# Kernel optimization log

Hardware: AMD Instinct MI355X
Metric: run time of the kernel (lower is better)

## Reference

```python
import jax, jax.numpy as jnp
from jax import lax
import numpy as np

D_MODEL = 1024
BATCH = 8
SEQ = 8192
DEPTH = 2
DEC_BATCH = 16
DEC_SEQ = 4096

GRID_W = 64
N_BRANCH = 3

NA_HEADS = 8
NA_HEAD_DIM = 64
NA_WIDTH = NA_HEADS * NA_HEAD_DIM
NA_WIN_ROWS = 8
NA_WIN_COLS = 16
NA_COL_BLOCK = 16
NA_KEY_COLS = 2 * NA_COL_BLOCK
NA_RPB_ROWS = 2 * NA_WIN_ROWS - 1
NA_RPB_COLS = 2 * NA_WIN_COLS - 1

MLA_HEADS = 8
MLA_NOPE = 64
MLA_ROPE = 32
MLA_QK = MLA_NOPE + MLA_ROPE
MLA_V = 64
MLA_WIDTH = MLA_HEADS * MLA_V
MLA_Q_RANK = 256
MLA_KV_RANK = 128
MLA_Q_BLOCK = 128
ROPE_THETA = 10000.0

RW_HEADS = 8
RW_HEAD_DIM = 64
RW_WIDTH = RW_HEADS * RW_HEAD_DIM
RW_DECAY_RANK = 64
RW_A_RANK = 64
RW_G_RANK = 128
RW_LN_EPS = 64e-5
RW_IN = 3 * RW_WIDTH + 2 * RW_DECAY_RANK + 2 * RW_A_RANK + RW_G_RANK
RW_SPLITS = (RW_WIDTH, 2 * RW_WIDTH, 3 * RW_WIDTH, 3 * RW_WIDTH + 2 * RW_DECAY_RANK, 3 * RW_WIDTH + 2 * RW_DECAY_RANK + 2 * RW_A_RANK)

D_FF = ((8 * D_MODEL // 3 + 255) // 256) * 256

IN_SIZES = (NA_WIDTH, NA_WIDTH, NA_WIDTH, MLA_Q_RANK, MLA_KV_RANK, MLA_ROPE, RW_IN, N_BRANCH * D_MODEL)
D_IN = sum(IN_SIZES)
IN_SPLITS = tuple(int(s) for s in np.cumsum(IN_SIZES)[:-1])
NORM_EPS = 1e-6


def rms_norm(x, g):
    xf = x.astype(jnp.float32)
    y = xf * lax.rsqrt(jnp.mean(xf * xf, axis=-1, keepdims=True) + NORM_EPS)
    return (y * g.astype(jnp.float32)).astype(x.dtype)


def axial_rope(seq_len):
    t = jnp.arange(seq_len, dtype=jnp.int32)
    row = (t // GRID_W).astype(jnp.float32)
    col = (t % GRID_W).astype(jnp.float32)
    n_freq = MLA_ROPE // 4
    inv_freq = ROPE_THETA ** (-jnp.arange(n_freq, dtype=jnp.float32) / n_freq)
    ang = jnp.concatenate([row[:, None] * inv_freq, col[:, None] * inv_freq], axis=-1)
    return jnp.cos(ang), jnp.sin(ang)


def apply_rope(x, cos, sin):
    half = x.shape[-1] // 2
    xf = x.astype(jnp.float32)
    x1, x2 = xf[..., :half], xf[..., half:]
    c = cos[None, :, None, :]
    s = sin[None, :, None, :]
    return jnp.concatenate([x1 * c - x2 * s, x1 * s + x2 * c], axis=-1).astype(x.dtype)


def neighbourhood_attention(q, k, v, rpb):
    b, L, h, dh = q.shape
    rows = L // GRID_W
    wr = min(NA_WIN_ROWS, rows)
    ncb = GRID_W // NA_COL_BLOCK
    qg = q.reshape(b, rows, ncb, NA_COL_BLOCK, h, dh)
    kg = k.reshape(b, rows, GRID_W, h, dh)
    vg = v.reshape(b, rows, GRID_W, h, dh)
    j = np.arange(ncb)
    kc_start = np.clip(j * NA_COL_BLOCK - NA_WIN_COLS // 2, 0, GRID_W - NA_KEY_COLS)
    key_cols = kc_start[:, None] + np.arange(NA_KEY_COLS)[None, :]
    q_cols = j[:, None] * NA_COL_BLOCK + np.arange(NA_COL_BLOCK)[None, :]
    win_start = np.clip(q_cols - NA_WIN_COLS // 2, 0, GRID_W - NA_WIN_COLS)
    kc = key_cols[:, None, :]
    col_ok = (kc >= win_start[:, :, None]) & (kc < win_start[:, :, None] + NA_WIN_COLS)
    dc_idx = np.clip(kc - q_cols[:, :, None] + NA_WIN_COLS - 1, 0, NA_RPB_COLS - 1)
    col_bias = rpb.astype(jnp.float32)[:, :, dc_idx]
    col_mask = jnp.asarray(col_ok)[None, None, :, :, None, :]
    scale = dh ** -0.5

    def one_row(r):
        rs = jnp.clip(r - wr // 2, 0, rows - wr)
        k_rows = lax.dynamic_slice_in_dim(kg, rs, wr, axis=1)
        v_rows = lax.dynamic_slice_in_dim(vg, rs, wr, axis=1)
        k_blk = k_rows[:, :, key_cols]
        v_blk = v_rows[:, :, key_cols]
        q_row = lax.dynamic_index_in_dim(qg, r, axis=1, keepdims=False)
        s = jnp.einsum('bjqhd,bwjkhd->bhjqwk', q_row, k_blk, preferred_element_type=jnp.float32) * scale
        dr_idx = rs + jnp.arange(wr) - r + NA_WIN_ROWS - 1
        bias = jnp.transpose(jnp.take(col_bias, dr_idx, axis=1), (0, 2, 3, 1, 4))
        s = jnp.where(col_mask, s + bias[None], -jnp.inf)
        p = jax.nn.softmax(s.reshape(b, h, ncb, NA_COL_BLOCK, wr * NA_KEY_COLS), axis=-1)
        p = p.reshape(s.shape).astype(v.dtype)
        o = jnp.einsum('bhjqwk,bwjkhd->bjqhd', p, v_blk)
        return o.reshape(b, GRID_W, h * dh)

    out = lax.map(one_row, jnp.arange(rows))
    return jnp.transpose(out, (1, 0, 2, 3)).reshape(b, L, h * dh)


def mla_attention(cq, ckv, kr, cq_norm, ckv_norm, w_uq, w_ukv, q_norm, k_norm, cos, sin):
    b, L, _ = cq.shape
    q = (rms_norm(cq, cq_norm) @ w_uq).reshape(b, L, MLA_HEADS, MLA_QK)
    kv = (rms_norm(ckv, ckv_norm) @ w_ukv).reshape(b, L, MLA_HEADS, MLA_NOPE + MLA_V)
    k_nope, v = kv[..., :MLA_NOPE], kv[..., MLA_NOPE:]
    k = jnp.concatenate([k_nope, jnp.broadcast_to(kr[:, :, None, :], (b, L, MLA_HEADS, MLA_ROPE))], axis=-1)
    q = rms_norm(q, q_norm)
    k = rms_norm(k, k_norm)
    q = jnp.concatenate([q[..., :MLA_NOPE], apply_rope(q[..., MLA_NOPE:], cos, sin)], axis=-1)
    k = jnp.concatenate([k[..., :MLA_NOPE], apply_rope(k[..., MLA_NOPE:], cos, sin)], axis=-1)
    nblk = L // MLA_Q_BLOCK
    qb = jnp.transpose(q.reshape(b, nblk, MLA_Q_BLOCK, MLA_HEADS, MLA_QK), (1, 0, 2, 3, 4))
    scale = MLA_QK ** -0.5

    def one_block(qi):
        s = jnp.einsum('bqhd,bkhd->bhqk', qi, k, preferred_element_type=jnp.float32) * scale
        p = jax.nn.softmax(s, axis=-1).astype(v.dtype)
        return jnp.einsum('bhqk,bkhd->bqhd', p, v)

    o = lax.map(one_block, qb)
    return jnp.transpose(o, (1, 0, 2, 3, 4)).reshape(b, L, MLA_WIDTH)


def centred_shift(p):
    prev = jnp.pad(p[:, :-1], ((0, 0), (1, 0), (0, 0)))
    nxt = jnp.pad(p[:, 1:], ((0, 0), (0, 1), (0, 0)))
    return 0.5 * (prev + nxt)


def to_heads(t):
    return t.reshape(t.shape[:-1] + (RW_HEADS, RW_HEAD_DIM))


def rwkv7_scan(r, w, k, v, kk, a, reverse):
    b, L, h, n = r.shape

    def step(S, inp):
        r_t, w_t, k_t, v_t, kk_t, a_t = inp
        s_kk = jnp.einsum('bhvk,bhk->bhv', S, kk_t)
        S = S * w_t[:, :, None, :] - s_kk[..., None] * (kk_t * a_t)[:, :, None, :] + v_t[..., None] * k_t[:, :, None, :]
        return S, jnp.einsum('bhvk,bhk->bhv', S, r_t)

    xs = tuple(jnp.moveaxis(t, 1, 0) for t in (r, w, k, v, kk, a))
    s0 = jnp.zeros((b, h, n, n), jnp.float32)
    _, ys = lax.scan(step, s0, xs, reverse=reverse)
    return jnp.moveaxis(ys, 0, 1)


def rwkv7_mix(p, mu, w0, w_up, a0, a_up, g_up, k_k, k_a, r_k, ln_w, ln_b):
    f32 = jnp.float32
    b, L, _ = p.shape
    p = p.astype(f32)
    p = p + mu.astype(f32) * (centred_shift(p) - p)
    r, k, v, wd, ad, gd = jnp.split(p, RW_SPLITS, axis=-1)
    wd = jnp.tanh(wd).reshape(b, L, 2, RW_DECAY_RANK)
    ad = ad.reshape(b, L, 2, RW_A_RANK)
    w_raw = w0.astype(f32) + jnp.einsum('bldr,drc->bldc', wd, w_up.astype(f32))
    decay = jnp.exp(-jnp.exp(-jax.nn.softplus(-w_raw) - 0.5))
    a = jax.nn.sigmoid(a0.astype(f32) + jnp.einsum('bldr,drc->bldc', ad, a_up.astype(f32)))
    g = jax.nn.sigmoid(gd) @ g_up.astype(f32)
    kk = to_heads(k * k_k.astype(f32))
    kk = kk * lax.rsqrt(jnp.sum(kk * kk, axis=-1, keepdims=True) + 1e-12)
    kd = k[:, :, None, :] * (1.0 + (a - 1.0) * k_a.astype(f32))
    rh, vh = to_heads(r), to_heads(v)
    y = (rwkv7_scan(rh, to_heads(decay[:, :, 0]), to_heads(kd[:, :, 0]), vh, kk, to_heads(a[:, :, 0]), False)
         + rwkv7_scan(rh, to_heads(decay[:, :, 1]), to_heads(kd[:, :, 1]), vh, kk, to_heads(a[:, :, 1]), True))
    mean = jnp.mean(y, axis=-1, keepdims=True)
    var = jnp.mean(jnp.square(y - mean), axis=-1, keepdims=True)
    y = ((y - mean) * lax.rsqrt(var + RW_LN_EPS)).reshape(b, L, RW_WIDTH) * ln_w.astype(f32) + ln_b.astype(f32)
    bonus = jnp.sum(rh[:, :, None] * to_heads(kd) * r_k.astype(f32), axis=(2, -1))
    y = y + (bonus[..., None] * vh).reshape(b, L, RW_WIDTH)
    return y * g


def encoder_trunk(x, norm1_g, w_in, b_gate, na_q_norm, na_k_norm, na_rpb, na_proj,
                  mla_cq_norm, mla_ckv_norm, mla_w_uq, mla_w_ukv, mla_q_norm, mla_k_norm, mla_proj,
                  rw_mu, rw_w0, rw_w_up, rw_a0, rw_a_up, rw_g_up, rw_k_k, rw_k_a, rw_r_k, rw_ln_w, rw_ln_b, rw_proj,
                  w_out, norm2_g, ffn_w_gate, ffn_w_up, ffn_w_down):
    b, L, d = x.shape
    cos, sin = axial_rope(L)
    for l in range(DEPTH):
        h = rms_norm(x, norm1_g[l])
        proj = h @ w_in[l]
        qa, ka, va, cq, ckv, kr, rw_cols, gate_in = jnp.split(proj, IN_SPLITS, axis=-1)
        qa = rms_norm(qa.reshape(b, L, NA_HEADS, NA_HEAD_DIM), na_q_norm[l])
        ka = rms_norm(ka.reshape(b, L, NA_HEADS, NA_HEAD_DIM), na_k_norm[l])
        va = va.reshape(b, L, NA_HEADS, NA_HEAD_DIM)
        y_a = neighbourhood_attention(qa, ka, va, na_rpb[l]) @ na_proj[l]
        y_b = mla_attention(cq, ckv, kr, mla_cq_norm[l], mla_ckv_norm[l], mla_w_uq[l], mla_w_ukv[l],
                            mla_q_norm[l], mla_k_norm[l], cos, sin) @ mla_proj[l]
        y_c = rwkv7_mix(rw_cols, rw_mu[l], rw_w0[l], rw_w_up[l], rw_a0[l], rw_a_up[l], rw_g_up[l],
                        rw_k_k[l], rw_k_a[l], rw_r_k[l], rw_ln_w[l], rw_ln_b[l]).astype(x.dtype) @ rw_proj[l]
        gates = jax.nn.sigmoid((gate_in + b_gate[l]).astype(jnp.float32)).astype(x.dtype).reshape(b, L, N_BRANCH, d)
        mixed = gates[:, :, 0] * y_a + gates[:, :, 1] * y_b + gates[:, :, 2] * y_c
        x = x + mixed @ w_out[l]
        h2 = rms_norm(x, norm2_g[l])
        x = x + (jax.nn.silu(h2 @ ffn_w_gate[l]) * (h2 @ ffn_w_up[l])) @ ffn_w_down[l]
    return x


def setup_inputs(seed: int = 0) -> dict:
    key = jax.random.key(seed)
    ks = iter(jax.random.split(key, 48))

    def nrm(shape, scale):
        return scale * jax.random.normal(next(ks), shape, dtype=jnp.float32)

    def gain(shape):
# ... rest of the reference not shown
```

## Files before the change

kernel.hip:

```cpp
#include <hip/hip_runtime.h>
#include <hip/hip_cooperative_groups.h>
#include <cstdio>
#include <cstdint>
namespace cg = cooperative_groups;
namespace pg8 {
#define PG8_LAS __attribute__((address_space(3)))
typedef unsigned short bf16_t;
typedef short bf16x8 __attribute__((ext_vector_type(8)));
typedef float f32x4 __attribute__((ext_vector_type(4)));
typedef unsigned u32x4 __attribute__((ext_vector_type(4)));
constexpr int BM = 256, BK = 64, HALF = 128, HTB = HALF * BK * 2  , STAGE_BYTES = 8 * HTB, NXCD = 8, WGM = 8;

__host__ __device__ __forceinline__ int lds_byte(int r, int c) { const int st = (r >> 4) * 2 + (c >> 5), rr = r & 15, cc = c & 31, ob = rr * 64 + cc * 2; return st * 1024 + (ob ^ (((ob >> 9) & 1) << 5)); }
__host__ __device__ __forceinline__ void stage_rc(int b, int& R, int& C) { const int st = b / 1024, sb = b % 1024, swz = sb ^ (((sb >> 9) & 1) << 5); R = (st >> 1) * 16 + swz / 64; C = (st & 1) * 32 + (swz % 64) / 2; }
__host__ __device__ __forceinline__ int perm32(int rho) { const int n = rho >> 4, i = rho & 15; return 8 * (i >> 2) + 4 * n + (i & 3); }

struct Unit { int pm, pn; };
struct Gemm { const bf16_t* A; const bf16_t* Bt; int M, N, K; };

struct StaticOrder {
    int nM, nN, nwg, G, c;
    __host__ __device__ void init(int M, int N, int G_, int c_) { nM = M / BM; nN = N / BM; nwg = nM * nN; G = G_; c = c_; }
    __host__ __device__ bool next(int i, Unit& u) const {
        const long L = (long)i * G + c; if (L >= nwg) return false;
        int wgid = (int)L; { const int q = nwg / NXCD, r = nwg % NXCD, xcd = wgid % NXCD, off = wgid / NXCD; wgid = (xcd < r ? xcd * (q + 1) : r * (q + 1) + (xcd - r) * q) + off; }
        const int nig = WGM * nN, gid = wgid / nig, fm = gid * WGM, gsz = (nM - fm) < WGM ? (nM - fm) : WGM;
        u.pm = fm + ((wgid % nig) % gsz); u.pn = (wgid % nig) / gsz; return true;
    }
    __device__ __forceinline__ void a_ready(const Unit&) const {}
    __device__ __forceinline__ void done(const Unit&) const {}
};

__device__ __forceinline__ unsigned cvt_pk_bf16(float lo, float hi) { unsigned r; asm volatile("v_cvt_pk_bf16_f32 %0, %1, %2" : "=v"(r) : "v"(lo), "v"(hi)); return r; }
typedef float f32x2 __attribute__((ext_vector_type(2)));
}
namespace pg8 {
template <class Epi, class Sched, bool ALIGN_EPI = false, bool SP2 = false>
__device__ __forceinline__ void gemm_phase(PG8_LAS unsigned char* lds, const Gemm g, const Sched& S, const Epi& E) {
    int tid_l = threadIdx.x; asm volatile("" : "+v"(tid_l)); const int tid = tid_l, wid = __builtin_amdgcn_readfirstlane(tid >> 6), lane = tid & 63, wr = wid >> 2, wc = wid & 3, fr = lane & 15, fq = lane >> 4;
    const int K = g.K, nt = K / BK;
    unsigned voffA[2], voffB[2];
#pragma unroll
    for (int i = 0; i < 2; ++i) { int R, C; stage_rc(tid * 16 + i * 8192, R, C); const int Rb = Epi::PERM ? ((R & ~31) + perm32(R & 31)) : R;
        voffA[i] = (unsigned)(R * K + C) * 2u; voffB[i] = (unsigned)(Rb * K + C) * 2u; }
    const size_t kstep = (size_t)(BK * 2);
    const size_t hstep = (size_t)HALF * K * 2;
    const size_t tstep = 2 * hstep;
    const unsigned ldsw = (unsigned)wid * 1024u;
    const int aoff = lds_byte(wr * 64 + fr, fq * 8), boff = lds_byte(wc * 32 + fr, fq * 8);
#define PG8_SA(b, h) (((b) * 2 + (h)) * HTB)
#define PG8_SB(b, h) ((4 + (b) * 2 + (h)) * HTB)
#define PG8_STAGE(bufoff, gbase, voff) do { _Pragma("unroll") for (int _i = 0; _i < 2; ++_i) \
        __builtin_amdgcn_global_load_lds((const unsigned*)((const char*)(gbase) + (voff)[_i]), (PG8_LAS unsigned*)(lds + (bufoff) + ldsw + _i * 8192), 16, 0, 0); } while (0)
#define PG8_LDA(dst, b, h) do { _Pragma("unroll") for (int m = 0; m < 4; ++m) _Pragma("unroll") for (int k = 0; k < 2; ++k) dst[m][k] = *(const PG8_LAS bf16x8*)(lds + PG8_SA(b, h) + aoff + m * 2048 + k * 1024); } while (0)
#define PG8_LDB(dst, b, h) do { _Pragma("unroll") for (int n = 0; n < 2; ++n) _Pragma("unroll") for (int k = 0; k < 2; ++k) dst[n][k] = *(const PG8_LAS bf16x8*)(lds + PG8_SB(b, h) + boff + n * 2048 + k * 1024); } while (0)
#define PG8_MMA(ai, bj, At, Bt) do { __builtin_amdgcn_s_setprio(1); _Pragma("unroll") for (int m = 0; m < 4; ++m) _Pragma("unroll") for (int n = 0; n < 2; ++n) _Pragma("unroll") for (int k = 0; k < 2; ++k) \
        acc[ai][bj][m][n] = __builtin_amdgcn_mfma_f32_16x16x32_bf16(Bt[n][k], At[m][k], acc[ai][bj][m][n], 0, 0, 0); __builtin_amdgcn_s_setprio(0); } while (0)
#define PG8_WAIT_V(n) asm volatile("s_waitcnt vmcnt(" #n ")" ::: "memory")
#define PG8_WAIT_L(n) asm volatile("s_waitcnt lgkmcnt(" #n ")" ::: "memory")
#define PG8_BAR __builtin_amdgcn_s_barrier()
#define PG8_SCHED __builtin_amdgcn_sched_barrier(0)
    Unit cur, nxt; int ui = 0;
    if (!S.next(0, cur)) return;
    f32x4 acc[2][2][4][2];
#pragma unroll
    for (int a = 0; a < 2; ++a)
#pragma unroll
        for (int b = 0; b < 2; ++b)
#pragma unroll
            for (int m = 0; m < 4; ++m)
#pragma unroll
                for (int n = 0; n < 2; ++n) acc[a][b][m][n] = (f32x4){0.f, 0.f, 0.f, 0.f};
    bf16x8 At[4][2], B0[2][2], B1[2][2];
    const char* cA = (const char*)g.A + (size_t)cur.pm * tstep; const char* cB = (const char*)g.Bt + (size_t)cur.pn * tstep;
    S.a_ready(cur);
    if constexpr (SP2) {
        PG8_STAGE(PG8_SB(0, 0), cB, voffB); PG8_STAGE(PG8_SB(0, 1), cB + hstep, voffB); PG8_STAGE(PG8_SA(0, 0), cA, voffA); PG8_STAGE(PG8_SA(0, 1), cA + hstep, voffA);
        if (wr == 1) PG8_BAR;
        PG8_WAIT_V(2); PG8_BAR;
        PG8_STAGE(PG8_SB(1, 0), cB + kstep, voffB); PG8_STAGE(PG8_SA(1, 0), cA + kstep, voffA); PG8_STAGE(PG8_SB(1, 1), cB + hstep + kstep, voffB);
        PG8_WAIT_V(6); PG8_BAR;
    } else {
        PG8_STAGE(PG8_SB(0, 0), cB, voffB); PG8_STAGE(PG8_SA(0, 0), cA, voffA); PG8_STAGE(PG8_SB(0, 1), cB + hstep, voffB); PG8_STAGE(PG8_SA(0, 1), cA + hstep, voffA);
        if (wr == 1) PG8_BAR;
        PG8_WAIT_V(4); PG8_BAR;
        PG8_STAGE(PG8_SB(1, 0), cB + kstep, voffB); PG8_STAGE(PG8_SA(1, 0), cA + kstep, voffA); PG8_STAGE(PG8_SB(1, 1), cB + hstep + kstep, voffB);
        PG8_WAIT_V(6); PG8_BAR;
    }
    for (;;) {
        const bool has_next = S.next(ui + 1, nxt);
        const char* nA = has_next ? (const char*)g.A + (size_t)nxt.pm * tstep : cA; const char* nB = has_next ? (const char*)g.Bt + (size_t)nxt.pn * tstep : cB;
        for (int t = 0; t < nt; t += 2) {
            const bool last = (t == nt - 2);
            const char* a1 = cA + (size_t)(t + 1) * kstep;
            const char* a2 = last ? nA : cA + (size_t)(t + 2) * kstep; const char* b2 = last ? nB : cB + (size_t)(t + 2) * kstep;
            const char* a3 = a2 + kstep; const char* b3 = b2 + kstep;
            if (last && has_next) S.a_ready(nxt);
            if constexpr (SP2) {
            PG8_LDB(B0, 0, 0); PG8_LDB(B1, 0, 1); PG8_SCHED; PG8_LDA(At, 0, 0); PG8_STAGE(PG8_SA(1, 1), a1 + hstep, voffA);
            PG8_WAIT_V(8); PG8_WAIT_L(0); PG8_BAR; PG8_MMA(0, 0, At, B0); PG8_MMA(0, 1, At, B1); PG8_BAR; PG8_SCHED;
            PG8_LDA(At, 0, 1); PG8_STAGE(PG8_SB(0, 0), b2, voffB); PG8_STAGE(PG8_SB(0, 1), b2 + hstep, voffB); PG8_STAGE(PG8_SA(0, 0), a2, voffA);
            PG8_WAIT_V(8); PG8_WAIT_L(0); PG8_BAR; PG8_MMA(1, 0, At, B0); PG8_MMA(1, 1, At, B1); PG8_BAR; PG8_SCHED;
            PG8_LDB(B0, 1, 0); PG8_LDB(B1, 1, 1); PG8_SCHED; PG8_LDA(At, 1, 0); PG8_STAGE(PG8_SA(0, 1), a2 + hstep, voffA);
            PG8_WAIT_V(8); PG8_WAIT_L(0); PG8_BAR; PG8_MMA(0, 0, At, B0); PG8_MMA(0, 1, At, B1); PG8_BAR; PG8_SCHED;
            PG8_LDA(At, 1, 1); PG8_STAGE(PG8_SB(1, 0), b3, voffB); PG8_STAGE(PG8_SB(1, 1), b3 + hstep, voffB); PG8_STAGE(PG8_SA(1, 0), a3, voffA);
            PG8_WAIT_V(8); PG8_WAIT_L(0); PG8_BAR; PG8_MMA(1, 0, At, B0); PG8_MMA(1, 1, At, B1); PG8_BAR; PG8_SCHED;
            } else {
            PG8_LDB(B0, 0, 0); PG8_SCHED; PG8_LDA(At, 0, 0); PG8_STAGE(PG8_SA(1, 1), a1 + hstep, voffA);
            PG8_WAIT_L(8); PG8_BAR; PG8_WAIT_L(0); PG8_MMA(0, 0, At, B0); PG8_BAR; PG8_SCHED;
            PG8_LDB(B1, 0, 1); PG8_STAGE(PG8_SB(0, 0), b2, voffB);
            PG8_BAR; PG8_WAIT_L(0); PG8_MMA(0, 1, At, B1); PG8_BAR;
            PG8_LDA(At, 0, 1); PG8_STAGE(PG8_SA(0, 0), a2, voffA);
            PG8_BAR; PG8_WAIT_L(0); PG8_MMA(1, 0, At, B0); PG8_BAR; PG8_SCHED;
            PG8_STAGE(PG8_SB(0, 1), b2 + hstep, voffB);
            PG8_WAIT_V(6); PG8_BAR; PG8_MMA(1, 1, At, B1); PG8_BAR;
            PG8_LDB(B0, 1, 0); PG8_SCHED; PG8_LDA(At, 1, 0); PG8_STAGE(PG8_SA(0, 1), a2 + hstep, voffA);
            PG8_WAIT_L(8); PG8_BAR; PG8_WAIT_L(0); PG8_MMA(0, 0, At, B0); PG8_BAR; PG8_SCHED;
            PG8_LDB(B1, 1, 1); PG8_STAGE(PG8_SB(1, 0), b3, voffB);
            PG8_BAR; PG8_WAIT_L(0); PG8_MMA(0, 1, At, B1); PG8_BAR;
            PG8_LDA(At, 1, 1); PG8_STAGE(PG8_SA(1, 0), a3, voffA);
            PG8_BAR; PG8_WAIT_L(0); PG8_MMA(1, 0, At, B0); PG8_BAR; PG8_SCHED;
            PG8_STAGE(PG8_SB(1, 1), b3 + hstep, voffB);
            PG8_WAIT_V(6); PG8_BAR; PG8_MMA(1, 1, At, B1); PG8_BAR;
            }
        }
        if constexpr (ALIGN_EPI) { if (wr == 0) PG8_BAR; }
        if constexpr (!Epi::AFTER_DRAIN) { E(acc, cur, wr, wc, fr, fq); S.done(cur); }
        if (!has_next) break;
#pragma unroll
        for (int a = 0; a < 2; ++a)
#pragma unroll
            for (int b = 0; b < 2; ++b)
#pragma unroll
                for (int m = 0; m < 4; ++m)
#pragma unroll
                    for (int n = 0; n < 2; ++n) acc[a][b][m][n] = (f32x4){0.f, 0.f, 0.f, 0.f};
        cur = nxt; cA = nA; cB = nB; ++ui;
        if constexpr (ALIGN_EPI) { if (wr == 1) PG8_BAR; }
    }
    PG8_WAIT_V(0);
    if constexpr (!ALIGN_EPI) { if (wr == 0) PG8_BAR; }
    PG8_BAR;
    if constexpr (Epi::AFTER_DRAIN) { E.fused(acc, cur, wr, wc, fr, fq, lds, wid, lane); S.done(cur); }
#undef PG8_SA
#undef PG8_SB
#undef PG8_STAGE
#undef PG8_LDA
#undef PG8_LDB
#undef PG8_MMA
#undef PG8_WAIT_V
#undef PG8_WAIT_L
#undef PG8_BAR
#undef PG8_SCHED
}
}

#define LAS __attribute__((address_space(3)))
typedef unsigned short bf16;
typedef unsigned v4u __attribute__((ext_vector_type(4)));
typedef unsigned v2u __attribute__((ext_vector_type(2)));
typedef float f32x4 __attribute__((ext_vector_type(4)));
typedef float f32x16 __attribute__((ext_vector_type(16)));
typedef short bf16x8 __attribute__((ext_vector_type(8)));
typedef short s16x4 __attribute__((ext_vector_type(4)));
typedef _Float16 h8 __attribute__((ext_vector_type(8)));

__device__ __forceinline__ unsigned pk2(float lo, float hi) { return pg8::cvt_pk_bf16(lo, hi); }
__device__ __forceinline__ float bflo(unsigned u) { return __uint_as_float(u << 16); }
__device__ __forceinline__ float bfhi(unsigned u) { return __uint_as_float(u & 0xffff0000u); }
__device__ __forceinline__ float bf2f(bf16 b) { return __uint_as_float(((unsigned)b) << 16); }
// ... 280 lines not shown
                const float pr = __shfl_xor(kr, 16);
                const float ro = (lane < 16) ? (kr * cs - pr * sn) : (pr * sn + kr * cs);
                krow[h * 96 + lane] = f2bf(kn); if (lane < 32) krow[h * 96 + 64 + lane] = f2bf(ro); }
        }
    }
}

__device__ __forceinline__ void phase_rw_post(CP pp, int l, const _Float16* rs, size_t asz, const bf16* yfb, bf16* yc, int Tg, int gw, int ngw, int lane) {
    const float* lnw = pp->in[25] + l * 512 + 8 * lane; const float* lnb = pp->in[26] + l * 512 + 8 * lane; const float* rk = pp->in[24] + l * 512 + 8 * lane;
    for (int t = gw; t < Tg; t += ngw) {
        const size_t o = (size_t)t * 512 + 8 * lane; float y[8], f[8];
        { const v4u a = *(const v4u*)(yfb + o); const v4u b = *(const v4u*)(yfb + asz + o); UNPACK8(a, y); UNPACK8(b, f); }
        float s = 0.f;
#pragma unroll
        for (int i = 0; i < 8; ++i) { y[i] += f[i]; s += y[i]; }
        const float mean = sum8(s) * (1.f / 64.f); float q = 0.f;
#pragma unroll
        for (int i = 0; i < 8; ++i) { y[i] -= mean; q += y[i] * y[i]; }
        const float rstd = rsqrtf(sum8(q) * (1.f / 64.f) + 64e-5f);
        const h8 r = *(const h8*)(rs + o), v = *(const h8*)(rs + asz + o), kd0 = *(const h8*)(rs + 7 * asz + o), kd1 = *(const h8*)(rs + 8 * asz + o);
        float b = 0.f;
#pragma unroll
        for (int i = 0; i < 8; ++i) b += (float)r[i] * ((float)kd0[i] + (float)kd1[i]) * rk[i];
        b = sum8(b);
        const v4u gv = *(const v4u*)(yc + o); UNPACK8(gv, f);
#pragma unroll
        for (int i = 0; i < 8; ++i) f[i] = (y[i] * rstd * lnw[i] + lnb[i] + b * (float)v[i]) * f[i];
        v4u w; PACK8(w, f); *(v4u*)(yc + o) = w;
    }
}

#define GAS __attribute__((address_space(1)))
typedef float f2 __attribute__((ext_vector_type(2)));
__device__ __forceinline__ float red8(float x) {
    asm("s_nop 1\n\tv_add_f32_dpp %0, %0, %0 quad_perm:[1,0,3,2] row_mask:0xf bank_mask:0xf bound_ctrl:1\n\ts_nop 1\n\t"
        "v_add_f32_dpp %0, %0, %0 quad_perm:[2,3,0,1] row_mask:0xf bank_mask:0xf bound_ctrl:1\n\ts_nop 1\n\t"
        "v_add_f32_dpp %0, %0, %0 row_half_mirror row_mask:0xf bank_mask:0xf bound_ctrl:1\n\ts_nop 1" : "+v"(x));
    return x;
}
constexpr int SCH = 32, SBUF = 6 * SCH * 256;
__device__ __forceinline__ void scan_unit(int u, int L, const _Float16* rs, size_t asz, bf16* yfb, LAS unsigned char* lds) {
    const int tid = ltid(); const int lane = tid & 63, w = tid >> 6, vr = lane >> 3, ko = lane & 7;
    const int dir = u & 1, sh = u >> 1, h = sh & 7, s = sh >> 3;
    const int kA = tid >> 8, lj = (tid >> 3) & 31, lp = tid & 7;
    const size_t tok0 = (size_t)s * L + (dir ? (L - 1 - lj) : lj);
    const long tstep = dir ? -(long)SCH * 512 : (long)SCH * 512;
    const size_t eoff = tok0 * 512 + h * 64 + lp * 8;
    const GAS _Float16* g0 = (const GAS _Float16*)(rs + (size_t)(kA ? 2 : 0) * asz + eoff);
    const GAS _Float16* g1 = (const GAS _Float16*)(rs + (size_t)(kA ? 5 + dir : 3 + dir) * asz + eoff);
    const GAS _Float16* g2 = (const GAS _Float16*)(rs + (size_t)(kA ? 1 : 7 + dir) * asz + eoff);
    const int ld0 = (((0 + kA) * SCH + lj) * 64 + lp * 8) * 4, ld1 = (((2 + kA) * SCH + lj) * 64 + lp * 8) * 4, ld2 = (((4 + kA) * SCH + lj) * 64 + lp * 8) * 4;
    GAS bf16* py = (GAS bf16*)(yfb + (size_t)dir * asz + ((size_t)s * L + (dir ? L - 1 : 0)) * 512 + h * 64 + 8 * w + vr);
    const long ystep = dir ? -512 : 512;
    const int rd = ko * 32, rdv = (5 * SCH * 64 + 8 * w + vr) * 4;
    f2 S[4];
#pragma unroll
    for (int i = 0; i < 4; ++i) S[i] = (f2){0.f, 0.f};
    h8 p0 = *(const GAS h8*)g0, p1 = *(const GAS h8*)g1, p2 = *(const GAS h8*)g2;
#define SCAN_PUT(bufo) do { f32x4 a, b; \
        a = (f32x4){(float)p0[0], (float)p0[1], (float)p0[2], (float)p0[3]}; b = (f32x4){(float)p0[4], (float)p0[5], (float)p0[6], (float)p0[7]}; *(LAS f32x4*)(lds + (bufo) + ld0) = a; *(LAS f32x4*)(lds + (bufo) + ld0 + 16) = b; \
        a = (f32x4){(float)p1[0], (float)p1[1], (float)p1[2], (float)p1[3]}; b = (f32x4){(float)p1[4], (float)p1[5], (float)p1[6], (float)p1[7]}; *(LAS f32x4*)(lds + (bufo) + ld1) = a; *(LAS f32x4*)(lds + (bufo) + ld1 + 16) = b; \
        a = (f32x4){(float)p2[0], (float)p2[1], (float)p2[2], (float)p2[3]}; b = (f32x4){(float)p2[4], (float)p2[5], (float)p2[6], (float)p2[7]}; *(LAS f32x4*)(lds + (bufo) + ld2) = a; *(LAS f32x4*)(lds + (bufo) + ld2 + 16) = b; } while (0)
    SCAN_PUT(0);
    __syncthreads();
    const int NC = L / SCH;
#pragma unroll 1
    for (int c = 0; c < NC; ++c) {
        const int cur = (c & 1) * SBUF;
        if (c + 1 < NC) { const long o = tstep * (long)(c + 1); p0 = *(const GAS h8*)(g0 + o); p1 = *(const GAS h8*)(g1 + o); p2 = *(const GAS h8*)(g2 + o); }
        LAS unsigned char* bp = lds + cur + rd;
        GAS bf16* pyc = py + ystep * (long)(c * SCH);
#pragma unroll 1
        for (int j0 = 0; j0 < SCH; j0 += 4) { float yv[4];
#pragma unroll
        for (int jj = 0; jj < 4; ++jj) { const int j = j0 + jj;
            const LAS unsigned char* q = bp + j * 256;
            const f32x4 r0 = *(const LAS f32x4*)(q), r1 = *(const LAS f32x4*)(q + 16);
            const f32x4 k0 = *(const LAS f32x4*)(q + SCH * 256), k1 = *(const LAS f32x4*)(q + SCH * 256 + 16);
            const f32x4 w0 = *(const LAS f32x4*)(q + 2 * SCH * 256), w1 = *(const LAS f32x4*)(q + 2 * SCH * 256 + 16);
            const f32x4 a0 = *(const LAS f32x4*)(q + 3 * SCH * 256), a1 = *(const LAS f32x4*)(q + 3 * SCH * 256 + 16);
            const f32x4 d0 = *(const LAS f32x4*)(q + 4 * SCH * 256), d1 = *(const LAS f32x4*)(q + 4 * SCH * 256 + 16);
            const float vv = *(const LAS float*)(lds + cur + rdv + j * 256);
            f2 pd = S[0] * k0.xy; pd = S[1] * k0.zw + pd; pd = S[2] * k1.xy + pd; pd = S[3] * k1.zw + pd;
            const float nskk = -red8(pd.x + pd.y);
            const f2 vv2 = (f2){vv, vv}, ns2 = (f2){nskk, nskk};
            f2 t;
            t = d0.xy * vv2; t = a0.xy * ns2 + t; S[0] = S[0] * w0.xy + t;
            t = d0.zw * vv2; t = a0.zw * ns2 + t; S[1] = S[1] * w0.zw + t;
            t = d1.xy * vv2; t = a1.xy * ns2 + t; S[2] = S[2] * w1.xy + t;
            t = d1.zw * vv2; t = a1.zw * ns2 + t; S[3] = S[3] * w1.zw + t;
            f2 qd = S[0] * r0.xy; qd = S[1] * r0.zw + qd; qd = S[2] * r1.xy + qd; qd = S[3] * r1.zw + qd;
            yv[jj] = red8(qd.x + qd.y);
        }
            if (ko == 0) {
#pragma unroll
                for (int jj = 0; jj < 4; ++jj) pyc[ystep * (j0 + jj)] = f2bf(yv[jj]); }
        }
        if (c + 1 < NC) SCAN_PUT(SBUF - cur);
        __syncthreads();
    }
#undef SCAN_PUT
}

constexpr int MKP = 208, MVP = 144, MBUF = 64 * MKP + 64 * MVP;
#define MLA_THR 6.0f
__device__ __forceinline__ float max3f(float a, float b, float c) { return fmaxf(fmaxf(a, b), c); }
__device__ __forceinline__ void mla_unit(int u, int L, const bf16* mraw, const bf16* mk, bf16* yb, LAS unsigned char* lds) {
    const int tid = ltid(), lane = tid & 63, w = tid >> 6, q32 = lane & 31, hi = lane >> 5;
    const int nqb = L >> 8, qb = u % nqb, sh = u / nqb, h = sh & 7, s = sh >> 3;
    const size_t base = (size_t)s * L; const int NT = L >> 6;
    const size_t qtok = base + qb * 256 + w * 32 + q32;
    bf16x8 qf[6];
#pragma unroll
    for (int ks = 0; ks < 6; ++ks) qf[ks] = *(const bf16x8*)(mraw + qtok * 1792 + h * 96 + ks * 16 + hi * 8);
    const int kkey0 = tid / 12, kch0 = tid % 12, kkey1 = (tid + 512) / 12, kch1 = (tid + 512) % 12; const bool k2 = tid < 256;
    const bf16* ks0 = mk + (base + kkey0) * 768 + h * 96 + kch0 * 8; const bf16* ks1 = mk + (base + kkey1) * 768 + h * 96 + kch1 * 8;
    const int vkey = tid >> 3, vch = tid & 7;
    const bf16* vs = mraw + (base + vkey) * 1792 + 768 + h * 128 + 64 + vch * 8;
    const int kd0 = kkey0 * MKP + kch0 * 16, kd1 = kkey1 * MKP + kch1 * 16, vd = 64 * MKP + vkey * MVP + vch * 16;
    v4u rk0, rk1 = {0u, 0u, 0u, 0u}, rv;
#define MLA_LOAD(t) do { const size_t adv_ = (size_t)(t) * 64; rk0 = *(const v4u*)(ks0 + adv_ * 768); if (k2) rk1 = *(const v4u*)(ks1 + adv_ * 768); rv = *(const v4u*)(vs + adv_ * 1792); } while (0)
#define MLA_PUT(bo) do { *(LAS v4u*)(lds + (bo) + kd0) = rk0; if (k2) *(LAS v4u*)(lds + (bo) + kd1) = rk1; *(LAS v4u*)(lds + (bo) + vd) = rv; } while (0)
    MLA_LOAD(0); MLA_PUT(0); MLA_LOAD(1); MLA_PUT(MBUF);
    __syncthreads();
    const int kmap = 16 * (q32 >> 4) + 8 * ((q32 >> 2) & 1) + (q32 & 3) + 4 * ((q32 >> 3) & 1);
    const int koff = kmap * MKP + hi * 16;
    const int voff = 64 * MKP + (8 * hi + ((lane & 15) >> 2)) * MVP + (16 * ((lane >> 4) & 1) + 4 * (lane & 3)) * 2;
    f32x16 o0 = {}, o1 = {}, negm = {}, pA0, pA1, pB0, pB1; float lsum = 0.f; v4u pw0, pw1, pw2, pw3;
    int b_prev = 0, b_cur = MBUF, b_next = 2 * MBUF;
#define MLA_KA(bo, ks) (*(const LAS bf16x8*)(lds + (bo) + koff + (ks) * 32))
#define MLA_KB(bo, ks) (*(const LAS bf16x8*)(lds + (bo) + koff + 32 * MKP + (ks) * 32))
#define MLA_QK2(C0, C1, bo, ks) do { C0 = __builtin_amdgcn_mfma_f32_32x32x16_bf16(MLA_KA(bo, ks), qf[ks], C0, 0, 0, 0); C1 = __builtin_amdgcn_mfma_f32_32x32x16_bf16(MLA_KB(bo, ks), qf[ks], C1, 0, 0, 0); } while (0)
#define MLA_FIN8(P, g, PW) do { float e0 = __builtin_amdgcn_exp2f(P[8 * g + 0]), e1 = __builtin_amdgcn_exp2f(P[8 * g + 1]), e2 = __builtin_amdgcn_exp2f(P[8 * g + 2]), e3 = __builtin_amdgcn_exp2f(P[8 * g + 3]), \
        e4 = __builtin_amdgcn_exp2f(P[8 * g + 4]), e5 = __builtin_amdgcn_exp2f(P[8 * g + 5]), e6 = __builtin_amdgcn_exp2f(P[8 * g + 6]), e7 = __builtin_amdgcn_exp2f(P[8 * g + 7]); \
        lsum += ((e0 + e1) + (e2 + e3)) + ((e4 + e5) + (e6 + e7)); PW.x = pk2(e0, e1); PW.y = pk2(e2, e3); PW.z = pk2(e4, e5); PW.w = pk2(e6, e7); } while (0)
#define MLA_VT(bo, kg, db) ({ const int vb_ = (bo) + voff + (kg) * 16 * MVP + (db) * 64; \
        const s16x4 t0_ = __builtin_amdgcn_ds_read_tr16_b64_v4i16((LAS s16x4*)(lds + vb_)), t1_ = __builtin_amdgcn_ds_read_tr16_b64_v4i16((LAS s16x4*)(lds + vb_ + 4 * MVP)); \
        (bf16x8){t0_[0], t0_[1], t0_[2], t0_[3], t1_[0], t1_[1], t1_[2], t1_[3]}; })
#define MLA_PV(bo, kg, PW) do { const bf16x8 pf_ = __builtin_bit_cast(bf16x8, PW); o0 = __builtin_amdgcn_mfma_f32_32x32x16_bf16(MLA_VT(bo, kg, 0), pf_, o0, 0, 0, 0); o1 = __builtin_amdgcn_mfma_f32_32x32x16_bf16(MLA_VT(bo, kg, 1), pf_, o1, 0, 0, 0); } while (0)
#define MLA_ROWMAX(C0, C1) ({ float a_ = max3f(C0[0], C0[1], C1[0]), b_ = max3f(C0[2], C0[3], C1[1]); a_ = max3f(a_, C1[2], C1[3]); \
        _Pragma("unroll") for (int r_ = 4; r_ < 16; r_ += 4) { a_ = max3f(a_, C0[r_], C0[r_ + 1]); b_ = max3f(b_, C0[r_ + 2], C0[r_ + 3]); a_ = max3f(a_, C1[r_], C1[r_ + 1]); b_ = max3f(b_, C1[r_ + 2], C1[r_ + 3]); } \
        const float m_ = fmaxf(a_, b_); fmaxf(m_, __shfl_xor(m_, 32)); })
#define MLA_STEP(P0, P1, C0, C1, j, HASNEXT) do { \
        if (HASNEXT) MLA_LOAD((j) + 1); \
        C0 = negm; C1 = negm; \
        MLA_QK2(C0, C1, b_cur, 0); MLA_QK2(C0, C1, b_cur, 1); MLA_FIN8(P0, 0, pw0); \
        MLA_QK2(C0, C1, b_cur, 2); MLA_FIN8(P0, 1, pw1); \
        MLA_QK2(C0, C1, b_cur, 3); MLA_FIN8(P1, 0, pw2); \
        MLA_QK2(C0, C1, b_cur, 4); MLA_FIN8(P1, 1, pw3); \
        MLA_QK2(C0, C1, b_cur, 5); \
        MLA_PV(b_prev, 0, pw0); MLA_PV(b_prev, 1, pw1); \
        const float mt_ = MLA_ROWMAX(C0, C1); \
        MLA_PV(b_prev, 2, pw2); MLA_PV(b_prev, 3, pw3); \
        if (__any(mt_ > MLA_THR)) { const float dl_ = fmaxf(mt_, 0.f); const float fs_ = __builtin_amdgcn_exp2f(-dl_); lsum *= fs_; \
            _Pragma("unroll") for (int r_ = 0; r_ < 16; ++r_) { C0[r_] -= dl_; C1[r_] -= dl_; negm[r_] -= dl_; o0[r_] *= fs_; o1[r_] *= fs_; } } \
        if (HASNEXT) MLA_PUT(b_next); \
        __syncthreads(); \
        { const int t_ = b_prev; b_prev = b_cur; b_cur = b_next; b_next = t_; } \
    } while (0)
    pA0 = negm; pA1 = negm;
#pragma unroll
    for (int ks = 0; ks < 6; ++ks) MLA_QK2(pA0, pA1, 0, ks);
    { const float m0 = MLA_ROWMAX(pA0, pA1);
#pragma unroll
      for (int r = 0; r < 16; ++r) { pA0[r] -= m0; pA1[r] -= m0; negm[r] = -m0; } }
    int jt = 1;
#pragma unroll 1
    for (; jt + 1 < NT; jt += 2) {
        MLA_STEP(pA0, pA1, pB0, pB1, jt, true);
        MLA_STEP(pB0, pB1, pA0, pA1, jt + 1, ((jt + 2) < NT));
    }
    if (jt < NT) { MLA_STEP(pA0, pA1, pB0, pB1, jt, false); pA0 = pB0; pA1 = pB1; }
    MLA_FIN8(pA0, 0, pw0); MLA_FIN8(pA0, 1, pw1); MLA_FIN8(pA1, 0, pw2); MLA_FIN8(pA1, 1, pw3);
    MLA_PV(b_prev, 0, pw0); MLA_PV(b_prev, 1, pw1); MLA_PV(b_prev, 2, pw2); MLA_PV(b_prev, 3, pw3);
    lsum += __shfl_xor(lsum, 32);
    const float inv = 1.f / lsum;
    bf16* orow = yb + qtok * 512 + h * 64 + 4 * hi;
#pragma unroll
    for (int rq = 0; rq < 4; ++rq) {
        v2u a, b; a.x = pk2(o0[4 * rq] * inv, o0[4 * rq + 1] * inv); a.y = pk2(o0[4 * rq + 2] * inv, o0[4 * rq + 3] * inv);
        b.x = pk2(o1[4 * rq] * inv, o1[4 * rq + 1] * inv); b.y = pk2(o1[4 * rq + 2] * inv, o1[4 * rq + 3] * inv);
        *(v2u*)(orow + 8 * rq) = a; *(v2u*)(orow + 32 + 8 * rq) = b;
    }
    __syncthreads();
#undef MLA_LOAD
#undef MLA_PUT
#undef MLA_KA
#undef MLA_KB
#undef MLA_QK2
#undef MLA_FIN8
#undef MLA_VT
#undef MLA_PV
#undef MLA_ROWMAX
#undef MLA_STEP
}

constexpr int NVP = 144;
__device__ __forceinline__ void na_unit(int u, int L, int l, const float* rpb_all, const bf16* proj, bf16* ya, LAS unsigned char* lds) {
    const int tid = ltid(); const int lane = tid & 63, w = tid >> 6, i16 = lane & 15, quad = lane >> 4;
    const int rows = L >> 6; const int hq = u & 3, sr = u >> 2, r = sr % rows, s = sr / rows;
    const int h = 2 * hq + (w >> 2), j = w & 3;
    const int rs = min(max(r - 4, 0), rows - 8), kc0 = min(max(16 * j - 8, 0), 32);
    const size_t base = (size_t)s * L;
    const size_t qtok = base + r * 64 + 16 * j + i16;
    bf16x8 qf[2];
    qf[0] = *(const bf16x8*)(proj + qtok * DPROJ + h * 64 + quad * 8); qf[1] = *(const bf16x8*)(proj + qtok * DPROJ + h * 64 + 32 + quad * 8);
    const int cA = (i16 >> 2) * 8 + (i16 & 3);
    f32x4 sa[8], sb[8];
#pragma unroll
    for (int wr = 0; wr < 8; ++wr) {
        const bf16* kp = proj + (base + (size_t)(rs + wr) * 64 + kc0 + cA) * DPROJ + C_KA + h * 64 + quad * 8;
        const bf16x8 ka0 = *(const bf16x8*)kp, ka1 = *(const bf16x8*)(kp + 32), kb0 = *(const bf16x8*)(kp + 4 * DPROJ), kb1 = *(const bf16x8*)(kp + 4 * DPROJ + 32);
        f32x4 a = {0.f, 0.f, 0.f, 0.f}, b = {0.f, 0.f, 0.f, 0.f};
        a = __builtin_amdgcn_mfma_f32_16x16x32_bf16(ka0, qf[0], a, 0, 0, 0); a = __builtin_amdgcn_mfma_f32_16x16x32_bf16(ka1, qf[1], a, 0, 0, 0);
        b = __builtin_amdgcn_mfma_f32_16x16x32_bf16(kb0, qf[0], b, 0, 0, 0); b = __builtin_amdgcn_mfma_f32_16x16x32_bf16(kb1, qf[1], b, 0, 0, 0);
        sa[wr] = a; sb[wr] = b;
    }
    const int qc = 16 * j + i16, wst = min(max(qc - 8, 0), 48);
    const float* rpb = rpb_all + (size_t)(l * 8 + h) * 15 * 31;
// ... 151 lines not shown
            if (u >= NTOT) break;
            if (u < NS) scan_unit(u, L, R.RS(), asz, R.RZ(), lds);
            else if (u < NS + NM) mla_unit(u - NS, L, R.RM(), R.RA(), R.RY() + asz, lds);
            else na_unit(u - NS - NM, L, l, pp->in[7], R.RP(), R.RY(), lds);
        }
    } break;
    case 6: {
        phase_rw_post(pp, l, R.RS(), asz, R.RZ(), R.RY() + 2 * asz, Tg, gw, ngw, lane);
    } break;
    case 7: gid0 = GM_GATE; gidn = 1; break;
    case 8: gid0 = GM_BR0; gidn = 3; break;
    case 9: gid0 = GM_OUT; gidn = 1; break;
    case 10: {
        phase_norm(xout, pp->in[29] + l * DM, R.RH(), Tg, gw, ngw, lane);
    } break;
    case 11: gid0 = GM_GU; gidn = 1; break;
    case 12: gid0 = GM_DN; gidn = 1; break;
    default: break;
    }
#pragma unroll 1
    for (int id = gid0; id < gid0 + gidn; ++id) {
        const unsigned char* wb = ws + W_OFF + (size_t)l * W_STRIDE;
        const bf16* A; const bf16* Bt; int N, K;
        switch (id) {
        case GM_IN:   A = R.RH(); Bt = (const bf16*)(wb + WO_IN); N = DPROJ; K = 1024; break;
        case GM_MU:   A = R.RA(); Bt = (const bf16*)(wb + WO_MU); N = 1792; K = 384; break;
        case GM_RU:   A = R.RA() + (size_t)Tg * 384; Bt = (const bf16*)(wb + WO_RU); N = 2560; K = 384; break;
        case GM_GATE: A = R.RH(); Bt = (const bf16*)(wb + WO_G); N = DGATE; K = 1024; break;
        case GM_BR0: case GM_BR1: case GM_BR2: A = R.RY() + (size_t)(id - GM_BR0) * asz; Bt = (const bf16*)(wb + WO_BR + (size_t)(id - GM_BR0) * MiB); N = DM; K = 512; break;
        case GM_OUT:  A = R.RM(); Bt = (const bf16*)(wb + WO_OUT); N = DM; K = 1024; break;
        case GM_GU:   A = R.RH(); Bt = (const bf16*)(wb + WO_GU); N = 2 * DFF; K = 1024; break;
        default:      A = R.RP(); Bt = (const bf16*)(wb + WO_DN); N = DM; K = DFF; break;
        }
        pg8::Gemm gm{A, Bt, Tg, N, K}; pg8::StaticOrder S; S.init(Tg, N, NB, bid_);
        EpiUni E{pp, id, l, g}; pg8::gemm_phase<EpiUni, pg8::StaticOrder, true, true>(lds, gm, S, E);
    }
}

__device__ __forceinline__ void run_phase0(CP pp, int part, LAS unsigned char* lds) {
    const int tid = ltid(), lane = tid & 63, wave = __builtin_amdgcn_readfirstlane(tid >> 6);
    const int NB = gridDim.x, gw = blockIdx.x * 8 + wave, ngw = NB * 8;
    const size_t gtid = (size_t)blockIdx.x * 512 + tid, ngt = (size_t)NB * 512;
    unsigned char* ws = pp->ws;
    if (part == 0) {
        for (int l = 0; l < 2; ++l) { unsigned char* wb = ws + W_OFF + (size_t)l * W_STRIDE;
            zero_bytes(wb + WO_IN + (size_t)NMAIN * 2048, (size_t)(DPROJ - NMAIN) * 2048, gtid, ngt);
            zero_bytes(wb + WO_MU, (size_t)1792 * 384 * 2, gtid, ngt);
            zero_bytes(wb + WO_RU, (size_t)2560 * 384 * 2, gtid, ngt); }
    } else {
        LAS float* scr = (LAS float*)(lds + wave * 16384);
#pragma unroll 1
        for (int l = 0; l < 2; ++l) { unsigned char* wb = ws + W_OFF + (size_t)l * W_STRIDE;
            const float* w_in = pp->in[3] + (size_t)l * DM * DIN;
            transpose_job(w_in, DIN, 1024, NMAIN, (bf16*)(wb + WO_IN), 1024, 0, 0, 0, scr, gw, ngw, lane);
            transpose_job(w_in + NMAIN, DIN, 1024, DGATE, (bf16*)(wb + WO_G), 1024, 0, 0, 0, scr, gw, ngw, lane);
            transpose_job(pp->in[8] + (size_t)l * 512 * 1024, 1024, 512, 1024, (bf16*)(wb + WO_BR), 512, 0, 0, 0, scr, gw, ngw, lane);
            transpose_job(pp->in[15] + (size_t)l * 512 * 1024, 1024, 512, 1024, (bf16*)(wb + WO_BR + 1 * MiB), 512, 0, 0, 0, scr, gw, ngw, lane);
            transpose_job(pp->in[27] + (size_t)l * 512 * 1024, 1024, 512, 1024, (bf16*)(wb + WO_BR + 2 * MiB), 512, 0, 0, 0, scr, gw, ngw, lane);
            transpose_job(pp->in[28] + (size_t)l * 1024 * 1024, 1024, 1024, 1024, (bf16*)(wb + WO_OUT), 1024, 0, 0, 0, scr, gw, ngw, lane);
            transpose_job(pp->in[30] + (size_t)l * 1024 * DFF, DFF, 1024, DFF, (bf16*)(wb + WO_GU), 1024, 0, 0, 1, scr, gw, ngw, lane);
            transpose_job(pp->in[31] + (size_t)l * 1024 * DFF, DFF, 1024, DFF, (bf16*)(wb + WO_GU), 1024, 0, 128, 1, scr, gw, ngw, lane);
            transpose_job(pp->in[32] + (size_t)l * DFF * 1024, 1024, DFF, 1024, (bf16*)(wb + WO_DN), DFF, 0, 0, 0, scr, gw, ngw, lane);
            transpose_job(pp->in[11] + (size_t)l * 256 * 768, 768, 256, 768, (bf16*)(wb + WO_MU), 384, 0, 0, 0, scr, gw, ngw, lane);
            transpose_job(pp->in[12] + (size_t)l * 128 * 1024, 1024, 128, 1024, (bf16*)(wb + WO_MU), 384, 256, 768, 0, scr, gw, ngw, lane);
#pragma unroll 1
            for (int d = 0; d < 2; ++d) {
                transpose_job(pp->in[18] + (size_t)(l * 2 + d) * 64 * 512, 512, 64, 512, (bf16*)(wb + WO_RU), 384, 64 * d, 512 * d, 0, scr, gw, ngw, lane);
// ... 48 lines not shown
```

Before: 24.23 ms.

## Skip zero K-blocks in MU/RU GEMMs, deepen MLA KV prefetch, restructure scan FMAs

Adds a per-column-tile K range to the GEMM so the MU and RU projections, whose weight matrices are mostly zero blocks, load and multiply only the nonzero K slices. The MLA attention loop now prefetches key/value tiles two steps ahead using a second register set, which hides more global-load latency at the cost of extra VGPRs. The RWKV scan step reorders its FMAs so the decay and value terms are computed before the cross-lane reduction, shortening the dependency chain, and replaces the inline-asm DPP reduction with builtins.

```diff
diff --git a/kernel.hip b/kernel.hip
--- a/kernel.hip
+++ b/kernel.hip
@@ -16,7 +16,12 @@
 __host__ __device__ __forceinline__ int perm32(int rho) { const int n = rho >> 4, i = rho & 15; return 8 * (i >> 2) + 4 * n + (i & 3); }
 
 struct Unit { int pm, pn; };
-struct Gemm { const bf16_t* A; const bf16_t* Bt; int M, N, K; };
+struct Gemm { const bf16_t* A; const bf16_t* Bt; int M, N, K; int kmode; };
+__device__ __forceinline__ void krange(int kmode, int pn, int K, int& kof, int& nt) {
+    kof = 0; nt = K / BK;
+    if (kmode == 1) { if (pn < 3) { nt = 4; } else { kof = 256; nt = 2; } }
+    else if (kmode == 2) { kof = (pn < 4) ? 0 : ((pn < 8) ? 128 : 256); nt = 2; }
+}
 
 struct StaticOrder {
     int nM, nN, nwg, G, c;
@@ -38,7 +43,7 @@
 template <class Epi, class Sched, bool ALIGN_EPI = false, bool SP2 = false>
 __device__ __forceinline__ void gemm_phase(PG8_LAS unsigned char* lds, const Gemm g, const Sched& S, const Epi& E) {
     int tid_l = threadIdx.x; asm volatile("" : "+v"(tid_l)); const int tid = tid_l, wid = __builtin_amdgcn_readfirstlane(tid >> 6), lane = tid & 63, wr = wid >> 2, wc = wid & 3, fr = lane & 15, fq = lane >> 4;
-    const int K = g.K, nt = K / BK;
+    const int K = g.K; int nt = K / BK;
     unsigned voffA[2], voffB[2];
 #pragma unroll
     for (int i = 0; i < 2; ++i) { int R, C; stage_rc(tid * 16 + i * 8192, R, C); const int Rb = Epi::PERM ? ((R & ~31) + perm32(R & 31)) : R;
@@ -72,7 +77,8 @@
 #pragma unroll
                 for (int n = 0; n < 2; ++n) acc[a][b][m][n] = (f32x4){0.f, 0.f, 0.f, 0.f};
     bf16x8 At[4][2], B0[2][2], B1[2][2];
-    const char* cA = (const char*)g.A + (size_t)cur.pm * tstep; const char* cB = (const char*)g.Bt + (size_t)cur.pn * tstep;
+    int kofc_; krange(g.kmode, cur.pn, K, kofc_, nt);
+    const char* cA = (const char*)g.A + (size_t)cur.pm * tstep + (size_t)kofc_ * 2; const char* cB = (const char*)g.Bt + (size_t)cur.pn * tstep + (size_t)kofc_ * 2;
     S.a_ready(cur);
     if constexpr (SP2) {
         PG8_STAGE(PG8_SB(0, 0), cB, voffB); PG8_STAGE(PG8_SB(0, 1), cB + hstep, voffB); PG8_STAGE(PG8_SA(0, 0), cA, voffA); PG8_STAGE(PG8_SA(0, 1), cA + hstep, voffA);
@@ -89,7 +95,8 @@
     }
     for (;;) {
         const bool has_next = S.next(ui + 1, nxt);
-        const char* nA = has_next ? (const char*)g.A + (size_t)nxt.pm * tstep : cA; const char* nB = has_next ? (const char*)g.Bt + (size_t)nxt.pn * tstep : cB;
+        int kofn_ = 0, ntn_ = nt; if (has_next) krange(g.kmode, nxt.pn, K, kofn_, ntn_);
+        const char* nA = has_next ? (const char*)g.A + (size_t)nxt.pm * tstep + (size_t)kofn_ * 2 : cA; const char* nB = has_next ? (const char*)g.Bt + (size_t)nxt.pn * tstep + (size_t)kofn_ * 2 : cB;
         for (int t = 0; t < nt; t += 2) {
             const bool last = (t == nt - 2);
             const char* a1 = cA + (size_t)(t + 1) * kstep;
@@ -135,7 +142,7 @@
                 for (int m = 0; m < 4; ++m)
 #pragma unroll
                     for (int n = 0; n < 2; ++n) acc[a][b][m][n] = (f32x4){0.f, 0.f, 0.f, 0.f};
-        cur = nxt; cA = nA; cB = nB; ++ui;
+        cur = nxt; cA = nA; cB = nB; nt = ntn_; ++ui;
         if constexpr (ALIGN_EPI) { if (wr == 1) PG8_BAR; }
     }
     PG8_WAIT_V(0);
@@ -482,12 +489,8 @@
 
 #define GAS __attribute__((address_space(1)))
 typedef float f2 __attribute__((ext_vector_type(2)));
-__device__ __forceinline__ float red8(float x) {
-    asm("s_nop 1\n\tv_add_f32_dpp %0, %0, %0 quad_perm:[1,0,3,2] row_mask:0xf bank_mask:0xf bound_ctrl:1\n\ts_nop 1\n\t"
-        "v_add_f32_dpp %0, %0, %0 quad_perm:[2,3,0,1] row_mask:0xf bank_mask:0xf bound_ctrl:1\n\ts_nop 1\n\t"
-        "v_add_f32_dpp %0, %0, %0 row_half_mirror row_mask:0xf bank_mask:0xf bound_ctrl:1\n\ts_nop 1" : "+v"(x));
-    return x;
-}
+#define DPP_ADD(x, ctrl) ((x) + __builtin_bit_cast(float, __builtin_amdgcn_update_dpp(0, __builtin_bit_cast(int, (x)), (ctrl), 0xF, 0xF, true)))
+__device__ __forceinline__ float red8(float x) { x = DPP_ADD(x, 0xB1); x = DPP_ADD(x, 0x4E); x = DPP_ADD(x, 0x141); return x; }
 constexpr int SCH = 32, SBUF = 6 * SCH * 256;
 __device__ __forceinline__ void scan_unit(int u, int L, const _Float16* rs, size_t asz, bf16* yfb, LAS unsigned char* lds) {
     const int tid = ltid(); const int lane = tid & 63, w = tid >> 6, vr = lane >> 3, ko = lane & 7;
@@ -531,15 +534,16 @@
             const f32x4 a0 = *(const LAS f32x4*)(q + 3 * SCH * 256), a1 = *(const LAS f32x4*)(q + 3 * SCH * 256 + 16);
             const f32x4 d0 = *(const LAS f32x4*)(q + 4 * SCH * 256), d1 = *(const LAS f32x4*)(q + 4 * SCH * 256 + 16);
             const float vv = *(const LAS float*)(lds + cur + rdv + j * 256);
-            f2 pd = S[0] * k0.xy; pd = S[1] * k0.zw + pd; pd = S[2] * k1.xy + pd; pd = S[3] * k1.zw + pd;
+            const f2 vv2 = (f2){vv, vv};
+            f2 e0 = S[0] * w0.xy, e1 = S[1] * w0.zw, e2 = S[2] * w1.xy, e3 = S[3] * w1.zw;
+            f2 pa = S[0] * k0.xy, pb = S[1] * k0.zw; pa = S[2] * k1.xy + pa; pb = S[3] * k1.zw + pb;
+            e0 = d0.xy * vv2 + e0; e1 = d0.zw * vv2 + e1; e2 = d1.xy * vv2 + e2; e3 = d1.zw * vv2 + e3;
+            const f2 pd = pa + pb;
             const float nskk = -red8(pd.x + pd.y);
-            const f2 vv2 = (f2){vv, vv}, ns2 = (f2){nskk, nskk};
-            f2 t;
-            t = d0.xy * vv2; t = a0.xy * ns2 + t; S[0] = S[0] * w0.xy + t;
-            t = d0.zw * vv2; t = a0.zw * ns2 + t; S[1] = S[1] * w0.zw + t;
-            t = d1.xy * vv2; t = a1.xy * ns2 + t; S[2] = S[2] * w1.xy + t;
-            t = d1.zw * vv2; t = a1.zw * ns2 + t; S[3] = S[3] * w1.zw + t;
-            f2 qd = S[0] * r0.xy; qd = S[1] * r0.zw + qd; qd = S[2] * r1.xy + qd; qd = S[3] * r1.zw + qd;
+            const f2 ns2 = (f2){nskk, nskk};
+            S[0] = a0.xy * ns2 + e0; S[1] = a0.zw * ns2 + e1; S[2] = a1.xy * ns2 + e2; S[3] = a1.zw * ns2 + e3;
+            f2 qa = S[0] * r0.xy, qb = S[1] * r0.zw; qa = S[2] * r1.xy + qa; qb = S[3] * r1.zw + qb;
+            const f2 qd = qa + qb;
             yv[jj] = red8(qd.x + qd.y);
         }
             if (ko == 0) {
@@ -568,9 +572,11 @@
     const int vkey = tid >> 3, vch = tid & 7;
     const bf16* vs = mraw + (base + vkey) * 1792 + 768 + h * 128 + 64 + vch * 8;
     const int kd0 = kkey0 * MKP + kch0 * 16, kd1 = kkey1 * MKP + kch1 * 16, vd = 64 * MKP + vkey * MVP + vch * 16;
-    v4u rk0, rk1 = {0u, 0u, 0u, 0u}, rv;
+    v4u rk0, rk1 = {0u, 0u, 0u, 0u}, rv, sk0, sk1 = {0u, 0u, 0u, 0u}, sv;
 #define MLA_LOAD(t) do { const size_t adv_ = (size_t)(t) * 64; rk0 = *(const v4u*)(ks0 + adv_ * 768); if (k2) rk1 = *(const v4u*)(ks1 + adv_ * 768); rv = *(const v4u*)(vs + adv_ * 1792); } while (0)
 #define MLA_PUT(bo) do { *(LAS v4u*)(lds + (bo) + kd0) = rk0; if (k2) *(LAS v4u*)(lds + (bo) + kd1) = rk1; *(LAS v4u*)(lds + (bo) + vd) = rv; } while (0)
+#define MLA_LOADB(t) do { const size_t adv_ = (size_t)(t) * 64; sk0 = *(const v4u*)(ks0 + adv_ * 768); if (k2) sk1 = *(const v4u*)(ks1 + adv_ * 768); sv = *(const v4u*)(vs + adv_ * 1792); } while (0)
+#define MLA_PUTB(bo) do { *(LAS v4u*)(lds + (bo) + kd0) = sk0; if (k2) *(LAS v4u*)(lds + (bo) + kd1) = sk1; *(LAS v4u*)(lds + (bo) + vd) = sv; } while (0)
     MLA_LOAD(0); MLA_PUT(0); MLA_LOAD(1); MLA_PUT(MBUF);
     __syncthreads();
     const int kmap = 16 * (q32 >> 4) + 8 * ((q32 >> 2) & 1) + (q32 & 3) + 4 * ((q32 >> 3) & 1);
@@ -591,8 +597,8 @@
 #define MLA_ROWMAX(C0, C1) ({ float a_ = max3f(C0[0], C0[1], C1[0]), b_ = max3f(C0[2], C0[3], C1[1]); a_ = max3f(a_, C1[2], C1[3]); \
         _Pragma("unroll") for (int r_ = 4; r_ < 16; r_ += 4) { a_ = max3f(a_, C0[r_], C0[r_ + 1]); b_ = max3f(b_, C0[r_ + 2], C0[r_ + 3]); a_ = max3f(a_, C1[r_], C1[r_ + 1]); b_ = max3f(b_, C1[r_ + 2], C1[r_ + 3]); } \
         const float m_ = fmaxf(a_, b_); fmaxf(m_, __shfl_xor(m_, 32)); })
-#define MLA_STEP(P0, P1, C0, C1, j, HASNEXT) do { \
-        if (HASNEXT) MLA_LOAD((j) + 1); \
+#define MLA_STEP(P0, P1, C0, C1, j, LOADX, PUTX) do { \
+        if ((j) + 2 < NT) LOADX((j) + 2); \
         C0 = negm; C1 = negm; \
         MLA_QK2(C0, C1, b_cur, 0); MLA_QK2(C0, C1, b_cur, 1); MLA_FIN8(P0, 0, pw0); \
         MLA_QK2(C0, C1, b_cur, 2); MLA_FIN8(P0, 1, pw1); \
@@ -604,7 +610,7 @@
         MLA_PV(b_prev, 2, pw2); MLA_PV(b_prev, 3, pw3); \
         if (__any(mt_ > MLA_THR)) { const float dl_ = fmaxf(mt_, 0.f); const float fs_ = __builtin_amdgcn_exp2f(-dl_); lsum *= fs_; \
             _Pragma("unroll") for (int r_ = 0; r_ < 16; ++r_) { C0[r_] -= dl_; C1[r_] -= dl_; negm[r_] -= dl_; o0[r_] *= fs_; o1[r_] *= fs_; } } \
-        if (HASNEXT) MLA_PUT(b_next); \
+        if ((j) + 1 < NT) PUTX(b_next); \
         __syncthreads(); \
         { const int t_ = b_prev; b_prev = b_cur; b_cur = b_next; b_next = t_; } \
     } while (0)
@@ -614,13 +620,14 @@
     { const float m0 = MLA_ROWMAX(pA0, pA1);
 #pragma unroll
       for (int r = 0; r < 16; ++r) { pA0[r] -= m0; pA1[r] -= m0; negm[r] = -m0; } }
+    MLA_LOADB(2);
     int jt = 1;
 #pragma unroll 1
     for (; jt + 1 < NT; jt += 2) {
-        MLA_STEP(pA0, pA1, pB0, pB1, jt, true);
-        MLA_STEP(pB0, pB1, pA0, pA1, jt + 1, ((jt + 2) < NT));
-    }
-    if (jt < NT) { MLA_STEP(pA0, pA1, pB0, pB1, jt, false); pA0 = pB0; pA1 = pB1; }
+        MLA_STEP(pA0, pA1, pB0, pB1, jt, MLA_LOAD, MLA_PUTB);
+        MLA_STEP(pB0, pB1, pA0, pA1, jt + 1, MLA_LOADB, MLA_PUT);
+    }
+    if (jt < NT) { MLA_STEP(pA0, pA1, pB0, pB1, jt, MLA_LOAD, MLA_PUTB); pA0 = pB0; pA1 = pB1; }
     MLA_FIN8(pA0, 0, pw0); MLA_FIN8(pA0, 1, pw1); MLA_FIN8(pA1, 0, pw2); MLA_FIN8(pA1, 1, pw3);
     MLA_PV(b_prev, 0, pw0); MLA_PV(b_prev, 1, pw1); MLA_PV(b_prev, 2, pw2); MLA_PV(b_prev, 3, pw3);
     lsum += __shfl_xor(lsum, 32);
@@ -635,6 +642,8 @@
     __syncthreads();
 #undef MLA_LOAD
 #undef MLA_PUT
+#undef MLA_LOADB
+#undef MLA_PUTB
 #undef MLA_KA
 #undef MLA_KB
 #undef MLA_QK2
@@ -852,7 +861,7 @@
         case GM_GU:   A = R.RH(); Bt = (const bf16*)(wb + WO_GU); N = 2 * DFF; K = 1024; break;
         default:      A = R.RP(); Bt = (const bf16*)(wb + WO_DN); N = DM; K = DFF; break;
         }
-        pg8::Gemm gm{A, Bt, Tg, N, K}; pg8::StaticOrder S; S.init(Tg, N, NB, bid_);
+        pg8::Gemm gm{A, Bt, Tg, N, K, (id == GM_MU) ? 1 : ((id == GM_RU) ? 2 : 0)}; pg8::StaticOrder S; S.init(Tg, N, NB, bid_);
         EpiUni E{pp, id, l, g}; pg8::gemm_phase<EpiUni, pg8::StaticOrder, true, true>(lds, gm, S, E);
     }
 }
```

After: 23.85 ms. Within noise of the previous version (-1.6%).
